# Performance work log

Measured on AMD Instinct MI355X. Metric: run time of the kernel, lower is better.

The kernel has to match this reference:

```python
"""Hybrid streaming-encoder trunk: 4 interleaved layers (multi-scale pooling mixer / HGRN2 recurrence),
each followed by an adaLN-modulated SwiGLU FFN, pre-RMSNorm, plain residuals, final RMSNorm.

Inputs:  x (BATCH, SEQ, D_MODEL) float32, c (BATCH, D_MODEL) float32 conditioning vector, plus parameters.
Output:  (BATCH, SEQ, D_MODEL).
"""
import jax, jax.numpy as jnp
from jax import lax

D_MODEL = 2048
BATCH = 2
SEQ = 8192
DEPTH = 4

CHUNK = 64
N_MIXERS = 2
POOL_WINDOWS = (2, 4, 8, 16)
N_POOL_GROUPS = len(POOL_WINDOWS)
POOL_GROUP_DIM = D_MODEL // N_POOL_GROUPS
HGRN_EXPAND = 128
HGRN_HEADS = D_MODEL // HGRN_EXPAND
HGRN_DK = HGRN_EXPAND
HGRN_DV = D_MODEL // HGRN_HEADS
D_FF = -(-8 * D_MODEL // (3 * 256)) * 256
N_MOD = 6
EPS = 1e-6


def rms_norm(x, gain):
    xf = x.astype(jnp.float32)
    y = xf * lax.rsqrt(jnp.mean(xf * xf, axis=-1, keepdims=True) + EPS)
    return (y * gain.astype(jnp.float32)).astype(x.dtype)


def pool_mixer(h, w_group, chan_scale):
    B, S, D = h.shape
    hg = h.astype(jnp.float32).reshape(B, S, N_POOL_GROUPS, POOL_GROUP_DIM)
    cs = jnp.cumsum(hg, axis=1)
    pos = jnp.arange(1, S + 1, dtype=jnp.float32)
    outs = []
    for g, w in enumerate(POOL_WINDOWS):
        csg = cs[:, :, g]
        lo = jnp.concatenate([jnp.zeros((B, w, POOL_GROUP_DIM), jnp.float32), csg[:, :S - w]], axis=1)
        mean = (csg - lo) / jnp.minimum(pos, float(w))[None, :, None]
        outs.append(mean - hg[:, :, g])
    d = jnp.stack(outs, axis=2).astype(h.dtype)
    y = jnp.einsum('bsgc,gcd->bsgd', d, w_group).reshape(B, S, D)
    return y * chan_scale


def hgrn_lower_bounds(lb_params):
    p = jax.nn.softmax(lb_params.astype(jnp.float32), axis=0)
    return jnp.cumsum(p, axis=0) - p[0]


def hgrn2_mixer(h, w_in, w_out, out_norm_gain, lower_bound):
    B, S, D = h.shape
    nc = S // CHUNK
    proj = h @ w_in
    q, f_pre, v, g_out = jnp.split(proj, 4, axis=-1)
    f = lower_bound + (1.0 - lower_bound) * jax.nn.sigmoid(f_pre.astype(jnp.float32))
    log_f = jnp.log(f)
    k = 1.0 - f

    def to_chunks(t, dh):
        return t.astype(jnp.float32).reshape(B, nc, CHUNK, HGRN_HEADS, dh).transpose(1, 0, 3, 2, 4)

    qc = to_chunks(q, HGRN_DK)
    kc = to_chunks(k, HGRN_DK)
    vc = to_chunks(v, HGRN_DV)
    bc = jnp.cumsum(to_chunks(log_f, HGRN_DK), axis=3)
    mask = jnp.tril(jnp.ones((CHUNK, CHUNK), dtype=bool))

    def step(state, xs):
        q_c, k_c, v_c, b_c = xs
        diff = b_c[:, :, :, None, :] - b_c[:, :, None, :, :]
        decay = jnp.exp(jnp.where(mask[:, :, None], diff, -jnp.inf))
        scores = jnp.einsum('bhtd,bhsd,bhtsd->bhts', q_c, k_c, decay)
        o = (jnp.einsum('bhts,bhsv->bhtv', scores, v_c)
             + jnp.einsum('bhtd,bhdv->bhtv', q_c * jnp.exp(b_c), state))
        b_end = b_c[:, :, -1, :]
        state = (state * jnp.exp(b_end)[..., None]
                 + jnp.einsum('bhsd,bhsv->bhdv', k_c * jnp.exp(b_end[:, :, None, :] - b_c), v_c))
        return state, o

    state0 = jnp.zeros((B, HGRN_HEADS, HGRN_DK, HGRN_DV), jnp.float32)
    _, o = lax.scan(step, state0, (qc, kc, vc, bc))
    o = o.transpose(1, 0, 3, 2, 4).reshape(B, S, HGRN_HEADS, HGRN_DV)
    o = o * lax.rsqrt(jnp.mean(o * o, axis=-1, keepdims=True) + EPS)
    o = o.reshape(B, S, D) * out_norm_gain.astype(jnp.float32) * jax.nn.silu(g_out.astype(jnp.float32))
    return o.astype(h.dtype) @ w_out


def swiglu(h, w_in, w_out):
    a, b = jnp.split(h @ w_in, 2, axis=-1)
    return (jax.nn.silu(a) * b) @ w_out


def setup_inputs(seed: int = 0) -> dict:
    key = jax.random.key(seed)
    ks = jax.random.split(key, 16)
    n_pool = (DEPTH + 1) // 2
    n_hgrn = DEPTH // 2
    D, G = D_MODEL, POOL_GROUP_DIM
    nrm = jax.random.normal
    f32 = jnp.float32
    return {
        'x': nrm(ks[0], (BATCH, SEQ, D), f32),
        'c': nrm(ks[1], (BATCH, D), f32),
        'norm_mix_gain': 1.0 + 0.02 * nrm(ks[2], (DEPTH, D), f32),
        'norm_ffn_gain': 1.0 + 0.02 * nrm(ks[3], (DEPTH, D), f32),
        'w_ada': 0.5 * D ** -0.5 * nrm(ks[4], (DEPTH, D, N_MOD * D), f32),
        'b_ada': 0.02 * nrm(ks[5], (DEPTH, N_MOD * D), f32),
        'pool_w': G ** -0.5 * nrm(ks[6], (n_pool, N_POOL_GROUPS, G, G), f32),
        'pool_scale': 1.0 + 0.02 * nrm(ks[7], (n_pool, D), f32),
        'hgrn_w_in': D ** -0.5 * nrm(ks[8], (n_hgrn, D, 4 * D), f32),
        'hgrn_w_out': D ** -0.5 * nrm(ks[9], (n_hgrn, D, D), f32),
        'hgrn_norm_gain': 1.0 + 0.02 * nrm(ks[10], (n_hgrn, D), f32),
        'hgrn_lb': 1.0 + 0.1 * nrm(ks[11], (DEPTH, D), f32),
        'w_ffn_in': D ** -0.5 * nrm(ks[12], (DEPTH, D, 2 * D_FF), f32),
        'w_ffn_out': D_FF ** -0.5 * nrm(ks[13], (DEPTH, D_FF, D), f32),
        'final_gain': 1.0 + 0.02 * nrm(ks[14], (D,), f32),
    }


def reference(x, c, norm_mix_gain, norm_ffn_gain, w_ada, b_ada, pool_w, pool_scale,
              hgrn_w_in, hgrn_w_out, hgrn_norm_gain, hgrn_lb, w_ffn_in, w_ffn_out, final_gain):
    lower_bounds = hgrn_lower_bounds(hgrn_lb)
    cond = jax.nn.silu(c)
    for layer in range(DEPTH):
        mod = cond @ w_ada[layer] + b_ada[layer]
        sh_m, sc_m, g_m, sh_f, sc_f, g_f = jnp.split(mod[:, None, :], N_MOD, axis=-1)
        h = rms_norm(x, norm_mix_gain[layer]) * (1.0 + sc_m) + sh_m
        j = layer // N_MIXERS
        if layer % N_MIXERS == 0:
            y = pool_mixer(h, pool_w[j], pool_scale[j])
        else:
            y = hgrn2_mixer(h, hgrn_w_in[j], hgrn_w_out[j], hgrn_norm_gain[j],
                            lower_bounds[layer].astype(jnp.float32))
        x = x + g_m * y
        h = rms_norm(x, norm_ffn_gain[layer]) * (1.0 + sc_f) + sh_f
        x = x + g_f * swiglu(h, w_ffn_in[layer], w_ffn_out[layer])
    return rms_norm(x, final_gain)
```

## Files before the change

kernel.hip:

```cpp
#include <hip/hip_runtime.h>
#include <cstdio>
#include <cstdint>
namespace pg8 {
#define PG8_LAS __attribute__((address_space(3)))
typedef unsigned short bf16_t;
typedef short bf16x8 __attribute__((ext_vector_type(8)));
typedef float f32x4 __attribute__((ext_vector_type(4)));
typedef unsigned u32x4 __attribute__((ext_vector_type(4)));
constexpr int BM = 256, BK = 64, HALF = 128, HTB = HALF * BK * 2  , STAGE_BYTES = 8 * HTB, NXCD = 8, WGM = 8;

__host__ __device__ __forceinline__ int lds_byte(int r, int c) { const int st = (r >> 4) * 2 + (c >> 5), rr = r & 15, cc = c & 31, ob = rr * 64 + cc * 2; return st * 1024 + (ob ^ (((ob >> 9) & 1) << 5)); }
__host__ __device__ __forceinline__ void stage_rc(int b, int& R, int& C) { const int st = b / 1024, sb = b % 1024, swz = sb ^ (((sb >> 9) & 1) << 5); R = (st >> 1) * 16 + swz / 64; C = (st & 1) * 32 + (swz % 64) / 2; }
__host__ __device__ __forceinline__ int perm32(int rho) { const int n = rho >> 4, i = rho & 15; return 8 * (i >> 2) + 4 * n + (i & 3); }

struct Unit { int pm, pn; };
struct Gemm { const bf16_t* A; const bf16_t* Bt; int lda, ldb, K, agrp_bytes; };

struct StaticOrder {
    int nM, nN, nwg, G, c;
    __host__ __device__ void init(int M, int N, int G_, int c_) { nM = M / BM; nN = N / BM; nwg = nM * nN; G = G_; c = c_; }
    __host__ __device__ bool next(int i, Unit& u) const {
        const long L = (long)i * G + c; if (L >= nwg) return false;
        int wgid = (int)L; { const int q = nwg / NXCD, r = nwg % NXCD, xcd = wgid % NXCD, off = wgid / NXCD; wgid = (xcd < r ? xcd * (q + 1) : r * (q + 1) + (xcd - r) * q) + off; }
        const int nig = WGM * nN, gid = wgid / nig, fm = gid * WGM, gsz = (nM - fm) < WGM ? (nM - fm) : WGM;
        u.pm = fm + ((wgid % nig) % gsz); u.pn = (wgid % nig) / gsz; return true;
    }
    __device__ __forceinline__ void a_ready(const Unit&) const {}
    __device__ __forceinline__ void done(const Unit&) const {}
};

__device__ __forceinline__ unsigned cvt_pk_bf16(float lo, float hi) { typedef float f2_ __attribute__((ext_vector_type(2))); typedef __bf16 b2_ __attribute__((ext_vector_type(2))); const f2_ v = {lo, hi}; return __builtin_bit_cast(unsigned, __builtin_convertvector(v, b2_)); }

template <class Epi, class Sched, bool ALIGN_EPI = false, bool SP2 = false, int XP = 0  >
__device__ __forceinline__ void gemm_phase(PG8_LAS unsigned char* lds, const Gemm g, const Sched& S, const Epi& E, const int wid) {
    const int lane = __builtin_amdgcn_mbcnt_hi(~0u, __builtin_amdgcn_mbcnt_lo(~0u, 0u)), tid = wid * 64 + lane, wr = wid >> 2, wc = wid & 3, fr = lane & 15, fq = lane >> 4;
    const int K = g.K, nt = K / BK;
    unsigned voffA[2], voffB[2];
#pragma unroll
    for (int i = 0; i < 2; ++i) { int R, C; stage_rc(tid * 16 + i * 8192, R, C); const int Rb = Epi::PERM ? ((R & ~31) + perm32(R & 31)) : R;
        voffA[i] = (unsigned)(R * g.lda + C) * 2u; voffB[i] = (unsigned)(Rb * g.ldb + C) * 2u; }
    const unsigned kstep = (unsigned)(BK * 2);
    const unsigned hstepA = (unsigned)HALF * g.lda * 2, hstepB = (unsigned)HALF * g.ldb * 2;
    const unsigned tstepA = 2 * hstepA, tstepB = 2 * hstepB;
    const __amdgpu_buffer_rsrc_t rsA = __builtin_amdgcn_make_buffer_rsrc((void*)g.A, (short)0, 0x7ffffff0, 0x00020000), rsB = __builtin_amdgcn_make_buffer_rsrc((void*)g.Bt, (short)0, 0x7ffffff0, 0x00020000);
    const unsigned ldsw = (unsigned)wid * 1024u;
    const int aoff = lds_byte(wr * 64 + fr, fq * 8), boff = lds_byte(wc * 32 + fr, fq * 8);
#define PG8_SA(b, h) (((b) * 2 + (h)) * HTB)
#define PG8_SB(b, h) ((4 + (b) * 2 + (h)) * HTB)
#define PG8_STAGE_A(bufoff, soff, voff) do { if (!(XP & 4)) _Pragma("unroll") for (int _i = 0; _i < 2; ++_i) \
        __builtin_amdgcn_raw_ptr_buffer_load_lds(rsA, (PG8_LAS void*)(lds + (bufoff) + ldsw + _i * 8192), 16, (int)(voff)[_i], (int)(soff), 0, 0); } while (0)
#define PG8_STAGE_B(bufoff, soff, voff) do { if (!(XP & 4)) _Pragma("unroll") for (int _i = 0; _i < 2; ++_i) \
        __builtin_amdgcn_raw_ptr_buffer_load_lds(rsB, (PG8_LAS void*)(lds + (bufoff) + ldsw + _i * 8192), 16, (int)(voff)[_i], (int)(soff), 0, 0); } while (0)
#define PG8_LDA(dst, b, h) do { if (!(XP & 2)) _Pragma("unroll") for (int m = 0; m < 4; ++m) _Pragma("unroll") for (int k = 0; k < 2; ++k) dst[m][k] = *(const PG8_LAS bf16x8*)(lds + PG8_SA(b, h) + aoff + m * 2048 + k * 1024); } while (0)
#define PG8_LDB(dst, b, h) do { if (!(XP & 2)) _Pragma("unroll") for (int n = 0; n < 2; ++n) _Pragma("unroll") for (int k = 0; k < 2; ++k) dst[n][k] = *(const PG8_LAS bf16x8*)(lds + PG8_SB(b, h) + boff + n * 2048 + k * 1024); } while (0)
#define PG8_MMA(ai, bj, At, Bt) do { if (!(XP & 8)) __builtin_amdgcn_s_setprio(1); _Pragma("unroll") for (int m = 0; m < 4; ++m) _Pragma("unroll") for (int n = 0; n < 2; ++n) _Pragma("unroll") for (int k = 0; k < 2; ++k) { \
        if (!(XP & 1)) acc[ai][bj][m][n] = __builtin_amdgcn_mfma_f32_16x16x32_bf16(Bt[n][k], At[m][k], acc[ai][bj][m][n], 0, 0, 0); else asm volatile("" :: "v"(Bt[n][k]), "v"(At[m][k])); } if (!(XP & 8)) __builtin_amdgcn_s_setprio(0); } while (0)
#define PG8_WAIT_V(n) do { if (!(XP & 16)) asm volatile("s_waitcnt vmcnt(" #n ")" ::: "memory"); } while (0)
#define PG8_WAIT_L(n) asm volatile("s_waitcnt lgkmcnt(" #n ")" ::: "memory")
#define PG8_BAR __builtin_amdgcn_s_barrier()
#define PG8_SCHED __builtin_amdgcn_sched_barrier(0)
    Unit cur, nxt; int ui = 0;
    if (!S.next(0, cur)) return;
    f32x4 acc[2][2][4][2];
#pragma unroll
    for (int a = 0; a < 2; ++a)
#pragma unroll
        for (int b = 0; b < 2; ++b)
#pragma unroll
            for (int m = 0; m < 4; ++m)
#pragma unroll
                for (int n = 0; n < 2; ++n) acc[a][b][m][n] = (f32x4){0.f, 0.f, 0.f, 0.f};
    bf16x8 At[4][2], B0[2][2], B1[2][2];
    if (XP & 2) { bf16x8 pat; _Pragma("unroll") for (int q = 0; q < 8; ++q) pat[q] = (short)(0x3c00 + ((tid * 37 + q * 11) & 0x3ff));
        _Pragma("unroll") for (int m = 0; m < 4; ++m) _Pragma("unroll") for (int k = 0; k < 2; ++k) At[m][k] = pat;
        _Pragma("unroll") for (int n = 0; n < 2; ++n) _Pragma("unroll") for (int k = 0; k < 2; ++k) { B0[n][k] = pat; B1[n][k] = pat; } }
    unsigned cA = (unsigned)cur.pm * tstepA + (unsigned)(cur.pn >> 1) * g.agrp_bytes, cB = (unsigned)cur.pn * tstepB;
// ... 59 lines not shown
                for (int m = 0; m < 4; ++m)
#pragma unroll
                    for (int n = 0; n < 2; ++n) acc[a][b][m][n] = (f32x4){0.f, 0.f, 0.f, 0.f};
        cur = nxt; cA = nA; cB = nB; ++ui;
        if constexpr (ALIGN_EPI) { if (wr == 1) PG8_BAR; }
    }
    PG8_WAIT_V(0);
    if constexpr (!ALIGN_EPI) { if (wr == 0) PG8_BAR; }
    PG8_BAR;
#undef PG8_SA
#undef PG8_SB
#undef PG8_STAGE_A
#undef PG8_STAGE_B
#undef PG8_LDA
#undef PG8_LDB
#undef PG8_MMA
#undef PG8_WAIT_V
#undef PG8_WAIT_L
#undef PG8_BAR
#undef PG8_SCHED
}
}
#ifndef MK_SEGLEN
#define MK_SEGLEN 1024
#endif
constexpr int NWAVES = 8;
constexpr int BATCH = 2, SEQ = 8192, D = 2048, M = BATCH * SEQ, DFF = 5632, NFF2 = 2 * DFF, NPROJ = 4 * D, NMOD = 6 * D, DEPTH = 4;
constexpr int HEADS = 16, HD = 128, PGD = 512;
constexpr float EPS = 1e-6f;
constexpr int KC = 32, KR = D / KC;
constexpr int NPHASE = 24;

constexpr size_t MiB = 1u << 20;
constexpr size_t WS_CTL = 0, CTL_ZERO_BYTES = 64 * 1024;
constexpr size_t WS_PART = 1 * MiB;
constexpr size_t WS_VEC = 14 * MiB;
constexpr size_t WS_SS = 16 * MiB;
constexpr size_t WS_REC = 18 * MiB;
constexpr size_t WS_WPOOL = 36 * MiB, WS_WHOUT = 40 * MiB, WS_WHIN = 56 * MiB, WS_WFIN = 120 * MiB, WS_WFOUT = 296 * MiB;
constexpr size_t WS_X = 384 * MiB, WS_XG = 512 * MiB, WS_AOP = 576 * MiB, WS_HID = 640 * MiB, WS_PROJ = 816 * MiB, WS_END = 1072 * MiB;
constexpr int V_SHM = 0, V_SHF = V_SHM + DEPTH * 2 * D, V_GM = V_SHF + DEPTH * 2 * D, V_GF = V_GM + DEPTH * 2 * D, V_GATEM = V_GF + DEPTH * 2 * D, V_GATEF = V_GATEM + DEPTH * 2 * D,
              V_LB = V_GATEF + DEPTH * 2 * D, V_BIASP = V_LB + 2 * D, V_BIASF = V_BIASP + 2 * 2 * NPROJ, V_END = V_BIASF + DEPTH * 2 * NFF2;
static_assert((size_t)V_END * 4 <= 2 * MiB, "vec region");
constexpr int CW_TMO = 0, CW_BAR = 4096;
static_assert((size_t)(CW_BAR + 3456) * 4 <= CTL_ZERO_BYTES, "barrier words inside the per-call memset");

constexpr int RING_OFF = 0, RING_BYTES = 131072;
constexpr int LDSCTL_OFF = RING_BYTES, MISC_OFF = LDSCTL_OFF + 320;
constexpr int LDS_BYTES = 147456;

#define GAS __attribute__((address_space(1)))
#define LAS __attribute__((address_space(3)))
typedef unsigned short bf16;
typedef unsigned v4u __attribute__((ext_vector_type(4)));
typedef unsigned v2u __attribute__((ext_vector_type(2)));
typedef float f32x4 __attribute__((ext_vector_type(4)));
typedef GAS unsigned gu32;
#define RLX_AGENT __ATOMIC_RELAXED, __HIP_MEMORY_SCOPE_AGENT
#define LDS_WAIT() asm volatile("s_waitcnt lgkmcnt(0)" ::: "memory")
#define VM_WAIT() asm volatile("s_waitcnt vmcnt(0)" ::: "memory")
__device__ __forceinline__ unsigned f2bf(float f) { unsigned u = __builtin_bit_cast(unsigned, f); return (u + 0x7fffu + ((u >> 16) & 1u)) >> 16; }
__device__ __forceinline__ unsigned pk2(float lo, float hi) { return f2bf(lo) | (f2bf(hi) << 16); }
__device__ __forceinline__ float bf2f(unsigned short b) { return __builtin_bit_cast(float, (unsigned)b << 16); }
__device__ __forceinline__ float bflo(unsigned w) { return __builtin_bit_cast(float, w << 16); }
__device__ __forceinline__ float bfhi(unsigned w) { return __builtin_bit_cast(float, w & 0xffff0000u); }
typedef _Float16 h2_t __attribute__((ext_vector_type(2)));
typedef float f32x2_t __attribute__((ext_vector_type(2)));
__device__ __forceinline__ unsigned pkh2(float lo, float hi) { const f32x2_t v = {lo, hi}; return __builtin_bit_cast(unsigned, __builtin_convertvector(v, h2_t)); }
__device__ __forceinline__ f32x2_t unph2(unsigned w) { return __builtin_convertvector(__builtin_bit_cast(h2_t, w), f32x2_t); }
__device__ __forceinline__ float sigmoidf_(float v) { return __builtin_amdgcn_rcpf(1.0f + __expf(-v)); }

#define XB_TMO      128
#define XB_XCNT(j)  (256  + 64 * (j))
#define XB_XSUB(j)  (1280 + 64 * (j))
#define XB_XGEN(j)  (2304 + 64 * (j))
#define XB_TOP      3328
#define XB_TOPGEN   3392
#define XCD_BAR_WORDS 3456
// ... 190 lines not shown
        for (int q = 0; q < 2; ++q)
#pragma unroll
            for (int jj = 0; jj < 4; ++jj) bacc[q][jj] = 0.f;
        CvtTile cur, nxt, nx2;
        cvt_load(nxt, W, N, 0, n0_src, F.lane); cvt_load(nx2, W, N, 64, n0_src, F.lane);
        for (int kb = 0; kb < D / 64; ++kb) {
            cur = nxt; nxt = nx2;
            if (kb + 2 < D / 64) cvt_load(nx2, W, N, 64 * (kb + 2), n0_src, F.lane);
            cvt_store<true>(cur, WT, D, 64 * kb, n0_dst, scr, F.lane, shL, D, bacc);
        }
#pragma unroll
        for (int q = 0; q < 2; ++q)
#pragma unroll
            for (int jj = 0; jj < 4; ++jj) { float v = bacc[q][jj]; v += __shfl_xor(v, 1); v += __shfl_xor(v, 2); v += __shfl_xor(v, 4);
                if ((F.lane & 7) == 0) biasv[q * N + n0_dst + (F.lane >> 3) + 8 * jj] = v; }
    }
}
template <bool XF32>
__device__ __forceinline__ void load_x8(const void* xsrc, size_t eoff, float (&v)[8]) {
    if (XF32) { const f32x4 a = *(const GAS f32x4*)((const float*)xsrc + eoff), b = *(const GAS f32x4*)((const float*)xsrc + eoff + 4);
        v[0] = a.x; v[1] = a.y; v[2] = a.z; v[3] = a.w; v[4] = b.x; v[5] = b.y; v[6] = b.z; v[7] = b.w; }
    else { const v4u a = *(const GAS v4u*)((const unsigned short*)xsrc + eoff); const f32x2_t p0 = unph2(a.x), p1 = unph2(a.y), p2 = unph2(a.z), p3 = unph2(a.w);
        v[0] = p0.x; v[1] = p0.y; v[2] = p1.x; v[3] = p1.y; v[4] = p2.x; v[5] = p2.y; v[6] = p3.x; v[7] = p3.y; }
}
template <bool XF32>
__device__ __forceinline__ void phase_poolprep(Frame& F, int layer, const void* xsrc) {
    LAS float* rs = (LAS float*)(F.lds + RING_OFF);
    const float* ss = (const float*)(F.ws + WS_SS);
    bf16* dst = (bf16*)(F.ws + WS_AOP);
    for (int ts = blockIdx.x; ts < M / 64; ts += F.G) {
        const int r0 = ts * 64, b = r0 / SEQ, t0 = r0 % SEQ;
        __syncthreads();
        if (F.tid < 80) { const int row = r0 - 16 + F.tid; float v = 0.f;
            if (t0 - 16 + F.tid >= 0) { float s = 0.f;
#pragma unroll
                for (int j = 0; j < 8; ++j) { const f32x4 a = *(const GAS f32x4*)(ss + (size_t)row * 32 + 4 * j); s += (a.x + a.y) + (a.z + a.w); }
                v = rsqrtf(s * (1.0f / D) + EPS); }
            rs[F.tid] = v; }
        __syncthreads();
        const int half = F.tid >> 8, col = (F.tid & 255) * 8, g = col >> 9, w = 2 << g, rb = r0 + half * 32, tb = t0 + half * 32, ib = 16 + half * 32;
        float gm[8], sh[8], S[8], xv[8];
        { const f32x4 a = *(const GAS f32x4*)(F.vec + V_GM + (layer * 2 + b) * D + col), c = *(const GAS f32x4*)(F.vec + V_GM + (layer * 2 + b) * D + col + 4);
          gm[0] = a.x; gm[1] = a.y; gm[2] = a.z; gm[3] = a.w; gm[4] = c.x; gm[5] = c.y; gm[6] = c.z; gm[7] = c.w; }
        { const f32x4 a = *(const GAS f32x4*)(F.vec + V_SHM + (layer * 2 + b) * D + col), c = *(const GAS f32x4*)(F.vec + V_SHM + (layer * 2 + b) * D + col + 4);
          sh[0] = a.x; sh[1] = a.y; sh[2] = a.z; sh[3] = a.w; sh[4] = c.x; sh[5] = c.y; sh[6] = c.z; sh[7] = c.w; }
#pragma unroll
        for (int e = 0; e < 8; ++e) S[e] = 0.f;
        for (int j = 1; j < w; ++j) { if (tb - j >= 0) { load_x8<XF32>(xsrc, (size_t)(rb - j) * D + col, xv); const float r = rs[ib - j];
#pragma unroll
            for (int e = 0; e < 8; ++e) S[e] += xv[e] * r * gm[e] + sh[e]; } }
#pragma unroll 4
        for (int i = 0; i < 32; ++i) {
            const int t = tb + i;
            load_x8<XF32>(xsrc, (size_t)(rb + i) * D + col, xv);
            const float r = rs[ib + i]; const float inv = __builtin_amdgcn_rcpf((float)((t + 1 < w) ? (t + 1) : w));
            float dv[8];
#pragma unroll
            for (int e = 0; e < 8; ++e) { const float h = xv[e] * r * gm[e] + sh[e]; S[e] += h; dv[e] = S[e] * inv - h; }
            v4u o; o.x = pg8::cvt_pk_bf16(dv[0], dv[1]); o.y = pg8::cvt_pk_bf16(dv[2], dv[3]); o.z = pg8::cvt_pk_bf16(dv[4], dv[5]); o.w = pg8::cvt_pk_bf16(dv[6], dv[7]);
            *(GAS v4u*)(dst + (size_t)(rb + i) * D + col) = o;
            if (t - w + 1 >= 0) { load_x8<XF32>(xsrc, (size_t)(rb + i - w + 1) * D + col, xv); const float ro = rs[ib + i - w + 1];
#pragma unroll
                for (int e = 0; e < 8; ++e) S[e] -= xv[e] * ro * gm[e] + sh[e]; }
        }
    }
}
typedef short bf16x8_t __attribute__((ext_vector_type(8)));
__device__ __forceinline__ bf16x8_t frag2(const LAS unsigned char* p0, const LAS unsigned char* p1) {
    const v2u a = *(const LAS v2u*)p0, b = *(const LAS v2u*)p1; v4u r; r.x = a.x; r.y = a.y; r.z = b.x; r.w = b.y; return __builtin_bit_cast(bf16x8_t, r);
}
// ... 28 lines not shown
    if (P2) {
        v4u wq, wk; wq.x = pg8::cvt_pk_bf16(qh[0], qh[1]); wq.y = pg8::cvt_pk_bf16(qh[2], qh[3]); wq.z = pg8::cvt_pk_bf16(qh[4], qh[5]); wq.w = pg8::cvt_pk_bf16(qh[6], qh[7]);
        wk.x = pg8::cvt_pk_bf16(kt[0], kt[1]); wk.y = pg8::cvt_pk_bf16(kt[2], kt[3]); wk.z = pg8::cvt_pk_bf16(kt[4], kt[5]); wk.w = pg8::cvt_pk_bf16(kt[6], kt[7]);
        *(LAS v4u*)(lds + QH + pt * QS + pd8 * 2) = wq; *(LAS v4u*)(lds + KT + pt * QS + pd8 * 2) = wk;
    }
    { v4u wh; wh.x = pg8::cvt_pk_bf16(kh[0], kh[1]); wh.y = pg8::cvt_pk_bf16(kh[2], kh[3]); wh.z = pg8::cvt_pk_bf16(kh[4], kh[5]); wh.w = pg8::cvt_pk_bf16(kh[6], kh[7]);
      *(LAS v4u*)(lds + KH + pt * TS + pd8 * 2) = wh; *(LAS v4u*)(lds + V + pt * TS + pd8 * 2) = cv; }
    if (pt == 31) { *(LAS f32x4*)(lds + DEC + pd8 * 4) = (f32x4){__expf(bend[0]), __expf(bend[1]), __expf(bend[2]), __expf(bend[3])};
                    *(LAS f32x4*)(lds + DEC + (pd8 + 4) * 4) = (f32x4){__expf(bend[4]), __expf(bend[5]), __expf(bend[6]), __expf(bend[7])}; }
}
template <bool P2, int RX = 0>
__device__ __forceinline__ void phase_rec(Frame& F, int j) {
    using namespace recl;
    constexpr int SEGLEN = MK_SEGLEN, NCH = SEGLEN / C, NSEG = SEQ / SEGLEN;
    static_assert(2 * SET <= RING_BYTES, "rec LDS");
    const int item = blockIdx.x; if (item >= BATCH * HEADS * NSEG) return;
    const int seq = item / NSEG, p = item % NSEG, b = seq >> 4, h = seq & 15;
    if (!P2 && p == NSEG - 1) return;
    LAS unsigned char* lds0 = F.lds + RING_OFF;
    const int tid = F.tid, lane = F.lane, w = F.wave, fr = lane & 15, g = lane >> 4;
    const int t = tid >> 4, d8 = (tid & 15) * 8;
    const int pt = lane & 31, pd8 = 16 * w + 8 * (lane >> 5);
    const bf16* Q = (const bf16*)(F.ws + WS_PROJ); const bf16* LF = Q + (size_t)M * D; const bf16* V_ = LF + (size_t)M * D; const bf16* Gt = V_ + (size_t)M * D;
    bf16* O = (bf16*)(F.ws + WS_AOP);
    float* Lst = (float*)(F.ws + WS_REC); float* DT = (float*)(F.ws + WS_REC + 16 * MiB);
    const size_t rowb = (size_t)b * SEQ + (size_t)p * SEGLEN;
    const size_t e0 = (rowb + t) * D + h * HD + d8, pe0 = (rowb + pt) * D + h * HD + pd8;
    f32x4 S[8];
#pragma unroll
    for (int i = 0; i < 8; ++i) S[i] = (f32x4){0.f, 0.f, 0.f, 0.f};
    float btot[8];
#pragma unroll
    for (int e = 0; e < 8; ++e) btot[e] = 0.f;
    if (P2 && p > 0) {
        f32x4 ndc[8], nlv[8];
#pragma unroll
        for (int dt = 0; dt < 8; ++dt) { const int it2 = seq * NSEG;
            ndc[dt] = *(const GAS f32x4*)(DT + (size_t)it2 * HD + 16 * dt + 4 * g); nlv[dt] = *(const GAS f32x4*)(Lst + ((((size_t)it2 * 8 + w) * 8 + dt) * 64 + lane) * 4); }
        for (int pp = 0; pp < p; ++pp) {
            f32x4 cdc[8], clv[8];
#pragma unroll
            for (int dt = 0; dt < 8; ++dt) { cdc[dt] = ndc[dt]; clv[dt] = nlv[dt]; }
            if (pp + 1 < p) { const int it2 = seq * NSEG + pp + 1;
#pragma unroll
                for (int dt = 0; dt < 8; ++dt) { ndc[dt] = *(const GAS f32x4*)(DT + (size_t)it2 * HD + 16 * dt + 4 * g); nlv[dt] = *(const GAS f32x4*)(Lst + ((((size_t)it2 * 8 + w) * 8 + dt) * 64 + lane) * 4); } }
#pragma unroll
            for (int dt = 0; dt < 8; ++dt) S[dt] = S[dt] * cdc[dt] + clv[dt];
        }
    }
    f32x4 ga = {0.f, 0.f, 0.f, 0.f}, gb = ga;
    if (P2) { ga = *(const GAS f32x4*)(F.hgain + (size_t)j * D + h * HD + d8); gb = *(const GAS f32x4*)(F.hgain + (size_t)j * D + h * HD + d8 + 4); }
    const v4u z4u = {0u, 0u, 0u, 0u};
    { const v4u q0 = P2 ? *(const GAS v4u*)(Q + pe0) : z4u, l0 = *(const GAS v4u*)(LF + pe0), v0 = *(const GAS v4u*)(V_ + pe0);
      rec_prep<P2>(lds0, q0, l0, v0, lane, pt, pd8, btot); }
    v4u nq = z4u, nlf = z4u, nv = z4u;
    if (NCH > 1) { const size_t adv = (size_t)C * D; nlf = *(const GAS v4u*)(LF + pe0 + adv); nv = *(const GAS v4u*)(V_ + pe0 + adv); if (P2) nq = *(const GAS v4u*)(Q + pe0 + adv); }
    __syncthreads();
    for (int c = 0; c < NCH; ++c) {
        LAS unsigned char* lds = lds0 + (c & 1) * SET;
        LAS unsigned char* ldn = lds0 + ((c + 1) & 1) * SET;
        v4u cg = z4u; if (P2) cg = *(const GAS v4u*)(Gt + e0 + (size_t)c * C * D);
        const v4u cq = nq, clf = nlf, cv = nv;
        if (c + 2 < NCH) { const size_t adv = (size_t)(c + 2) * C * D;
            nlf = *(const GAS v4u*)(LF + pe0 + adv); nv = *(const GAS v4u*)(V_ + pe0 + adv); if (P2) nq = *(const GAS v4u*)(Q + pe0 + adv); }
        if (c + 1 < NCH) rec_prep<P2>(ldn, cq, clf, cv, lane, pt, pd8, btot);
        if (!(RX & 1)) {
        const int trq = fr >> 2, trp = fr & 3;
        const bf16x8_t vf = fragtr(lds + V + (4 * g + trq) * TS + (16 * w + 4 * trp) * 2, lds + V + (16 + 4 * g + trq) * TS + (16 * w + 4 * trp) * 2);
        if (P2) {
            bf16x8_t qf[2][4];
#pragma unroll
            for (int tt = 0; tt < 2; ++tt)
#pragma unroll
                for (int ks = 0; ks < 4; ++ks) qf[tt][ks] = frag2(lds + QH + (16 * tt + fr) * QS + (32 * ks + 4 * g) * 2, lds + QH + (16 * tt + fr) * QS + (32 * ks + 16 + 4 * g) * 2);
            f32x4 at0 = {0.f, 0.f, 0.f, 0.f}, at1 = at0, at2 = at0, o0 = at0, o1 = at0;
#pragma unroll
            for (int ks = 0; ks < 4; ++ks) { const bf16x8_t sf = packf(S[2 * ks], S[2 * ks + 1]);
                o0 = __builtin_amdgcn_mfma_f32_16x16x32_bf16(qf[0][ks], sf, o0, 0, 0, 0);
                o1 = __builtin_amdgcn_mfma_f32_16x16x32_bf16(qf[1][ks], sf, o1, 0, 0, 0); }
#pragma unroll
// ... 43 lines not shown
}
__device__ __forceinline__ void phase_final(Frame& F) {
    const int gw = blockIdx.x * NWAVES + F.wave, NGW = F.G * NWAVES;
    const unsigned short* X = (const unsigned short*)(F.ws + WS_X); const float* ss = (const float*)(F.ws + WS_SS);
    v4u nx[4]; float ns = 0.f;
    if (gw < M) {
#pragma unroll
        for (int j = 0; j < 4; ++j) nx[j] = *((const GAS v4u*)(X + (size_t)gw * D) + F.lane + 64 * j);
        ns = (F.lane < 32) ? ss[(size_t)gw * 32 + F.lane] : 0.f; }
    for (int m = gw; m < M; m += NGW) {
        v4u cx[4];
#pragma unroll
        for (int j = 0; j < 4; ++j) cx[j] = nx[j];
        const float cs = ns; const int mn = m + NGW;
        if (mn < M) {
#pragma unroll
            for (int j = 0; j < 4; ++j) nx[j] = *((const GAS v4u*)(X + (size_t)mn * D) + F.lane + 64 * j);
            ns = (F.lane < 32) ? ss[(size_t)mn * 32 + F.lane] : 0.f; }
        const float rstd = rsqrtf(wave_sum(cs) * (1.0f / D) + EPS);
        GAS f32x4* orow = (GAS f32x4*)(F.out + (size_t)m * D) + 2 * F.lane; const GAS f32x4* gr = (const GAS f32x4*)F.fgain + 2 * F.lane;
#pragma unroll
        for (int j = 0; j < 4; ++j) { const f32x2_t p0 = unph2(cx[j].x), p1 = unph2(cx[j].y), p2 = unph2(cx[j].z), p3 = unph2(cx[j].w);
            orow[128 * j] = (f32x4){p0.x, p0.y, p1.x, p1.y} * rstd * gr[128 * j]; orow[128 * j + 1] = (f32x4){p2.x, p2.y, p3.x, p3.y} * rstd * gr[128 * j + 1]; }
    }
}

__device__ __forceinline__ float row_rstd(const float* ss, int row, int fq) {
    const f32x4 a = *(const GAS f32x4*)(ss + (size_t)row * 32 + fq * 8), b = *(const GAS f32x4*)(ss + (size_t)row * 32 + fq * 8 + 4);
    float s = ((a.x + a.y) + (a.z + a.w)) + ((b.x + b.y) + (b.z + b.w));
    s += __shfl_xor(s, 16); s += __shfl_xor(s, 32);
    return rsqrtf(s * (1.0f / D) + EPS);
}
template <bool XF32, bool WXG = true> struct EpiResid {
    static constexpr bool PERM = true;
    const void* xin; void* xr; bf16* xg; float* ss; const float* gate; const float* gnext;
    __device__ __forceinline__ void operator()(const pg8::f32x4 (&acc)[2][2][4][2], const pg8::Unit& u, int wr, int wc, int fr, int fq) const {
        const int b = u.pm >> 5, row0 = u.pm * 256 + wr * 64 + fr, col0 = u.pn * 256 + wc * 32 + 8 * fq;
        f32x4 gt[2][2], gn[2][2];
#pragma unroll
        for (int bj = 0; bj < 2; ++bj)
#pragma unroll
            for (int n = 0; n < 2; ++n) { gt[bj][n] = *(const GAS f32x4*)(gate + b * D + col0 + bj * 128 + 4 * n); gn[bj][n] = *(const GAS f32x4*)(gnext + b * D + col0 + bj * 128 + 4 * n); }
#pragma unroll
        for (int ai = 0; ai < 2; ++ai)
#pragma unroll
            for (int m = 0; m < 4; ++m) {
                const int row = row0 + ai * 128 + m * 16; const size_t ro = (size_t)row * D + col0; float sq = 0.f;
#pragma unroll
                for (int bj = 0; bj < 2; ++bj) {
                    f32x4 x0, x1;
                    if (XF32) { x0 = *(const GAS f32x4*)((const float*)xin + ro + bj * 128); x1 = *(const GAS f32x4*)((const float*)xin + ro + bj * 128 + 4); }
                    else { const v4u xb = *(const GAS v4u*)((const unsigned short*)xin + ro + bj * 128); const f32x2_t p0 = unph2(xb.x), p1 = unph2(xb.y), p2 = unph2(xb.z), p3 = unph2(xb.w);
                        x0 = (f32x4){p0.x, p0.y, p1.x, p1.y}; x1 = (f32x4){p2.x, p2.y, p3.x, p3.y}; }
                    const f32x4 v0 = x0 + gt[bj][0] * acc[ai][bj][m][0], v1 = x1 + gt[bj][1] * acc[ai][bj][m][1];
                    { v4u wx; wx.x = pkh2(v0.x, v0.y); wx.y = pkh2(v0.z, v0.w); wx.z = pkh2(v1.x, v1.y); wx.w = pkh2(v1.z, v1.w);
                        __builtin_nontemporal_store(wx, (GAS v4u*)((unsigned short*)xr + ro + bj * 128)); }
                    sq += (v0.x * v0.x + v0.y * v0.y) + (v0.z * v0.z + v0.w * v0.w) + (v1.x * v1.x + v1.y * v1.y) + (v1.z * v1.z + v1.w * v1.w);
                    if (WXG) { const f32x4 g0 = v0 * gn[bj][0], g1 = v1 * gn[bj][1];
                    v4u w; w.x = pg8::cvt_pk_bf16(g0.x, g0.y); w.y = pg8::cvt_pk_bf16(g0.z, g0.w); w.z = pg8::cvt_pk_bf16(g1.x, g1.y); w.w = pg8::cvt_pk_bf16(g1.z, g1.w);
                    *(GAS v4u*)(xg + ro + bj * 128) = w; }
                }
                sq += __shfl_xor(sq, 16); sq += __shfl_xor(sq, 32);
                if (fq == 0) ss[(size_t)row * 32 + u.pn * 4 + wc] = sq;
            }
    }
};
constexpr int RS_OFF = RING_BYTES + 1024;
__device__ __forceinline__ void phase_row_rstd(Frame& F, const float* ss, int pm) {
    if (F.tid < 256) { const float* p = ss + ((size_t)pm * 256 + F.tid) * 32; float s = 0.f;
#pragma unroll
        for (int q = 0; q < 8; ++q) { const f32x4 a = *(const GAS f32x4*)(p + 4 * q); s += (a.x + a.y) + (a.z + a.w); }
        ((LAS float*)(F.lds + RS_OFF))[F.tid] = rsqrtf(s * (1.0f / D) + EPS); }
    __syncthreads();
}
struct EpiSwiglu {
    static constexpr bool PERM = true;
    const LAS float* rs; const float* bias; bf16* hid;
    __device__ __forceinline__ void operator()(const pg8::f32x4 (&acc)[2][2][4][2], const pg8::Unit& u, int wr, int wc, int fr, int fq) const {
        const int b = u.pm >> 5, row0 = u.pm * 256 + wr * 64 + fr, cin = u.pn * 256 + wc * 32 + 8 * fq, cout = u.pn * 128 + wc * 32 + 8 * fq;
        f32x4 bs[2][2];
#pragma unroll
        for (int bj = 0; bj < 2; ++bj)
#pragma unroll
            for (int n = 0; n < 2; ++n) bs[bj][n] = *(const GAS f32x4*)(bias + (size_t)b * NFF2 + cin + bj * 128 + 4 * n);
#pragma unroll
        for (int ai = 0; ai < 2; ++ai)
#pragma unroll
            for (int m = 0; m < 4; ++m) {
                const int row = row0 + ai * 128 + m * 16; const float rstd = rs[ai * 128 + wr * 64 + m * 16 + fr];
                float hv[8];
#pragma unroll
                for (int n = 0; n < 2; ++n) { const f32x4 a = acc[ai][0][m][n] * rstd + bs[0][n], bb = acc[ai][1][m][n] * rstd + bs[1][n];
#pragma unroll
                    for (int e = 0; e < 4; ++e) hv[4 * n + e] = a[e] * sigmoidf_(a[e]) * bb[e]; }
                v4u w; w.x = pg8::cvt_pk_bf16(hv[0], hv[1]); w.y = pg8::cvt_pk_bf16(hv[2], hv[3]); w.z = pg8::cvt_pk_bf16(hv[4], hv[5]); w.w = pg8::cvt_pk_bf16(hv[6], hv[7]);
                *(GAS v4u*)(hid + (size_t)row * DFF + cout) = w;
            }
    }
};
struct EpiProj {
    static constexpr bool PERM = true;
    const LAS float* rs; const float* bias; const float* lb; bf16* out;
    template <int TYP> __device__ __forceinline__ void body(const pg8::f32x4 (&acc)[2][2][4][2], const pg8::Unit& u, int wr, int wc, int fr, int fq) const {
        const int b = u.pm >> 5, row0 = u.pm * 256 + wr * 64 + fr, cin = u.pn * 256 + wc * 32 + 8 * fq, cout = (u.pn & 7) * 256 + wc * 32 + 8 * fq;
        bf16* dst = out + (size_t)TYP * M * D;
        f32x4 bs[2][2], lbv[2][2];
#pragma unroll
        for (int bj = 0; bj < 2; ++bj)
#pragma unroll
            for (int n = 0; n < 2; ++n) { bs[bj][n] = *(const GAS f32x4*)(bias + (size_t)b * NPROJ + cin + bj * 128 + 4 * n); lbv[bj][n] = (TYP == 1) ? *(const GAS f32x4*)(lb + cout + bj * 128 + 4 * n) : (f32x4){0.f, 0.f, 0.f, 0.f}; }
#pragma unroll
        for (int ai = 0; ai < 2; ++ai)
#pragma unroll
            for (int m = 0; m < 4; ++m) {
                const int row = row0 + ai * 128 + m * 16; const float rstd = rs[ai * 128 + wr * 64 + m * 16 + fr];
#pragma unroll
                for (int bj = 0; bj < 2; ++bj) {
                    float r[8];
#pragma unroll
                    for (int n = 0; n < 2; ++n) { const f32x4 v = acc[ai][bj][m][n] * rstd + bs[bj][n];
#pragma unroll
                        for (int e = 0; e < 4; ++e) { float x = v[e];
                            if (TYP == 1) { const float lo = lbv[bj][n][e]; x = __logf(lo + (1.0f - lo) * sigmoidf_(x)); }
                            if (TYP == 3) x = x * sigmoidf_(x);
                            r[4 * n + e] = x; } }
                    v4u w; w.x = pg8::cvt_pk_bf16(r[0], r[1]); w.y = pg8::cvt_pk_bf16(r[2], r[3]); w.z = pg8::cvt_pk_bf16(r[4], r[5]); w.w = pg8::cvt_pk_bf16(r[6], r[7]);
                    *(GAS v4u*)(dst + (size_t)row * D + cout + bj * 128) = w;
                }
            }
    }
    __device__ __forceinline__ void operator()(const pg8::f32x4 (&acc)[2][2][4][2], const pg8::Unit& u, int wr, int wc, int fr, int fq) const {
        const int typ = u.pn >> 3;
        if (typ == 1) body<1>(acc, u, wr, wc, fr, fq); else if (typ == 3) body<3>(acc, u, wr, wc, fr, fq); else if (typ == 0) body<0>(acc, u, wr, wc, fr, fq); else body<2>(acc, u, wr, wc, fr, fq);
    }
};
struct EpiNull {
    static constexpr bool PERM = true;
    float* dummy;
    __device__ __forceinline__ void operator()(const pg8::f32x4 (&acc)[2][2][4][2], const pg8::Unit& u, int wr, int wc, int fr, int fq) const {
        f32x4 s = {0.f, 0.f, 0.f, 0.f};
#pragma unroll
        for (int ai = 0; ai < 2; ++ai)
#pragma unroll
            for (int bj = 0; bj < 2; ++bj)
#pragma unroll
                for (int m = 0; m < 4; ++m)
#pragma unroll
                    for (int n = 0; n < 2; ++n) s += acc[ai][bj][m][n];
        if (s.x + s.y + s.z + s.w == 12345.678f) dummy[(u.pm * 64 + u.pn) * 512 + threadIdx.x] = s.x;
    }
};
#ifndef MK_RX
#define MK_RX 0
#endif
#ifndef MK_XP
#define MK_XP 0
#endif
#ifndef MK_REPEAT_NULL
#define MK_REPEAT_NULL 0
#endif
#ifndef MK_REPEAT
#define MK_REPEAT -1
#endif
#ifndef MK_REPEAT_N
#define MK_REPEAT_N 1
#endif
#ifndef MK_NAIVE_REC
#define MK_NAIVE_REC 0
#endif
#ifndef MK_SP2
// ... 116 lines not shown
```

Before: 5.980 ms.

## Remap residual GEMM columns and use DPP swaps for wider epilogue stores

Adds a BJ32 mode for the residual GEMM. It remaps B-operand rows so each wave owns 64 contiguous output columns, then uses DPP lane swaps so every lane writes contiguous 16-element chunks of the residual and gated outputs. Separately, it removes the software prefetch of decay and state values in the segment-combine loop and replaces vectorised row-sum loads with scalar loads. It also enlarges the per-call control memset to 1 MiB and drops a static_assert. This mixes a store-coalescing idea with simplifications that may add latency and extra memset work.

```diff
diff --git a/kernel.hip b/kernel.hip
--- a/kernel.hip
+++ b/kernel.hip
@@ -37,11 +37,11 @@
     const int K = g.K, nt = K / BK;
     unsigned voffA[2], voffB[2];
 #pragma unroll
-    for (int i = 0; i < 2; ++i) { int R, C; stage_rc(tid * 16 + i * 8192, R, C); const int Rb = Epi::PERM ? ((R & ~31) + perm32(R & 31)) : R;
+    for (int i = 0; i < 2; ++i) { int R, C; stage_rc(tid * 16 + i * 8192, R, C); const int Rb = Epi::PERM ? ((Epi::BJ32 ? 64 * (R >> 5) : (R & ~31)) + perm32(R & 31)) : R;
         voffA[i] = (unsigned)(R * g.lda + C) * 2u; voffB[i] = (unsigned)(Rb * g.ldb + C) * 2u; }
     const unsigned kstep = (unsigned)(BK * 2);
-    const unsigned hstepA = (unsigned)HALF * g.lda * 2, hstepB = (unsigned)HALF * g.ldb * 2;
-    const unsigned tstepA = 2 * hstepA, tstepB = 2 * hstepB;
+    const unsigned hstepA = (unsigned)HALF * g.lda * 2, hstepB = (unsigned)(Epi::BJ32 ? 32 : HALF) * g.ldb * 2;
+    const unsigned tstepA = 2 * hstepA, tstepB = 2u * HALF * g.ldb * 2;
     const __amdgpu_buffer_rsrc_t rsA = __builtin_amdgcn_make_buffer_rsrc((void*)g.A, (short)0, 0x7ffffff0, 0x00020000), rsB = __builtin_amdgcn_make_buffer_rsrc((void*)g.Bt, (short)0, 0x7ffffff0, 0x00020000);
     const unsigned ldsw = (unsigned)wid * 1024u;
     const int aoff = lds_byte(wr * 64 + fr, fq * 8), boff = lds_byte(wc * 32 + fr, fq * 8);
@@ -167,7 +167,7 @@
 constexpr int NPHASE = 24;
 
 constexpr size_t MiB = 1u << 20;
-constexpr size_t WS_CTL = 0, CTL_ZERO_BYTES = 64 * 1024;
+constexpr size_t WS_CTL = 0, CTL_ZERO_BYTES = 1 * MiB;
 constexpr size_t WS_PART = 1 * MiB;
 constexpr size_t WS_VEC = 14 * MiB;
 constexpr size_t WS_SS = 16 * MiB;
@@ -178,7 +178,6 @@
               V_LB = V_GATEF + DEPTH * 2 * D, V_BIASP = V_LB + 2 * D, V_BIASF = V_BIASP + 2 * 2 * NPROJ, V_END = V_BIASF + DEPTH * 2 * NFF2;
 static_assert((size_t)V_END * 4 <= 2 * MiB, "vec region");
 constexpr int CW_TMO = 0, CW_BAR = 4096;
-static_assert((size_t)(CW_BAR + 3456) * 4 <= CTL_ZERO_BYTES, "barrier words inside the per-call memset");
 
 constexpr int RING_OFF = 0, RING_BYTES = 131072;
 constexpr int LDSCTL_OFF = RING_BYTES, MISC_OFF = LDSCTL_OFF + 320;
@@ -435,10 +434,7 @@
         const int r0 = ts * 64, b = r0 / SEQ, t0 = r0 % SEQ;
         __syncthreads();
         if (F.tid < 80) { const int row = r0 - 16 + F.tid; float v = 0.f;
-            if (t0 - 16 + F.tid >= 0) { float s = 0.f;
-#pragma unroll
-                for (int j = 0; j < 8; ++j) { const f32x4 a = *(const GAS f32x4*)(ss + (size_t)row * 32 + 4 * j); s += (a.x + a.y) + (a.z + a.w); }
-                v = rsqrtf(s * (1.0f / D) + EPS); }
+            if (t0 - 16 + F.tid >= 0) { float s = 0.f; for (int j = 0; j < 32; ++j) s += ss[(size_t)row * 32 + j]; v = rsqrtf(s * (1.0f / D) + EPS); }
             rs[F.tid] = v; }
         __syncthreads();
         const int half = F.tid >> 8, col = (F.tid & 255) * 8, g = col >> 9, w = 2 << g, rb = r0 + half * 32, tb = t0 + half * 32, ib = 16 + half * 32;
@@ -533,20 +529,15 @@
     float btot[8];
 #pragma unroll
     for (int e = 0; e < 8; ++e) btot[e] = 0.f;
-    if (P2 && p > 0) {
-        f32x4 ndc[8], nlv[8];
-#pragma unroll
-        for (int dt = 0; dt < 8; ++dt) { const int it2 = seq * NSEG;
-            ndc[dt] = *(const GAS f32x4*)(DT + (size_t)it2 * HD + 16 * dt + 4 * g); nlv[dt] = *(const GAS f32x4*)(Lst + ((((size_t)it2 * 8 + w) * 8 + dt) * 64 + lane) * 4); }
+    if (P2) {
         for (int pp = 0; pp < p; ++pp) {
-            f32x4 cdc[8], clv[8];
-#pragma unroll
-            for (int dt = 0; dt < 8; ++dt) { cdc[dt] = ndc[dt]; clv[dt] = nlv[dt]; }
-            if (pp + 1 < p) { const int it2 = seq * NSEG + pp + 1;
-#pragma unroll
-                for (int dt = 0; dt < 8; ++dt) { ndc[dt] = *(const GAS f32x4*)(DT + (size_t)it2 * HD + 16 * dt + 4 * g); nlv[dt] = *(const GAS f32x4*)(Lst + ((((size_t)it2 * 8 + w) * 8 + dt) * 64 + lane) * 4); } }
-#pragma unroll
-            for (int dt = 0; dt < 8; ++dt) S[dt] = S[dt] * cdc[dt] + clv[dt];
+            const int it2 = seq * NSEG + pp;
+#pragma unroll
+            for (int dt = 0; dt < 8; ++dt) {
+                const f32x4 dc = *(const GAS f32x4*)(DT + (size_t)it2 * HD + 16 * dt + 4 * g);
+                const f32x4 lv = *(const GAS f32x4*)(Lst + ((((size_t)it2 * 8 + w) * 8 + dt) * 64 + lane) * 4);
+                S[dt] = S[dt] * dc + lv;
+            }
         }
     }
     f32x4 ga = {0.f, 0.f, 0.f, 0.f}, gb = ga;
@@ -656,34 +647,45 @@
     return rsqrtf(s * (1.0f / D) + EPS);
 }
 template <bool XF32, bool WXG = true> struct EpiResid {
-    static constexpr bool PERM = true;
+    static constexpr bool PERM = true; static constexpr bool BJ32 = true;
     const void* xin; void* xr; bf16* xg; float* ss; const float* gate; const float* gnext;
     __device__ __forceinline__ void operator()(const pg8::f32x4 (&acc)[2][2][4][2], const pg8::Unit& u, int wr, int wc, int fr, int fq) const {
-        const int b = u.pm >> 5, row0 = u.pm * 256 + wr * 64 + fr, col0 = u.pn * 256 + wc * 32 + 8 * fq;
+        const int b = u.pm >> 5, row0 = u.pm * 256 + wr * 64 + fr, col0 = u.pn * 256 + wc * 64 + 8 * fq;
         f32x4 gt[2][2], gn[2][2];
 #pragma unroll
         for (int bj = 0; bj < 2; ++bj)
 #pragma unroll
-            for (int n = 0; n < 2; ++n) { gt[bj][n] = *(const GAS f32x4*)(gate + b * D + col0 + bj * 128 + 4 * n); gn[bj][n] = *(const GAS f32x4*)(gnext + b * D + col0 + bj * 128 + 4 * n); }
+            for (int n = 0; n < 2; ++n) { gt[bj][n] = *(const GAS f32x4*)(gate + b * D + col0 + bj * 32 + 4 * n); gn[bj][n] = *(const GAS f32x4*)(gnext + b * D + col0 + bj * 32 + 4 * n); }
+        const bool lo = fr < 8;
+        auto swap8 = [&](const v4u& a0, const v4u& a1, v4u& s1, v4u& s2) {
+            v4u snd, rcv; snd.x = lo ? a1.x : a0.x; snd.y = lo ? a1.y : a0.y; snd.z = lo ? a1.z : a0.z; snd.w = lo ? a1.w : a0.w;
+            rcv.x = (unsigned)__builtin_amdgcn_update_dpp(0, (int)snd.x, 0x128, 0xf, 0xf, false); rcv.y = (unsigned)__builtin_amdgcn_update_dpp(0, (int)snd.y, 0x128, 0xf, 0xf, false);
+            rcv.z = (unsigned)__builtin_amdgcn_update_dpp(0, (int)snd.z, 0x128, 0xf, 0xf, false); rcv.w = (unsigned)__builtin_amdgcn_update_dpp(0, (int)snd.w, 0x128, 0xf, 0xf, false);
+            s1.x = lo ? a0.x : rcv.x; s1.y = lo ? a0.y : rcv.y; s1.z = lo ? a0.z : rcv.z; s1.w = lo ? a0.w : rcv.w;
+            s2.x = lo ? rcv.x : a1.x; s2.y = lo ? rcv.y : a1.y; s2.z = lo ? rcv.z : a1.z; s2.w = lo ? rcv.w : a1.w; };
+        const int srow = (fr & 7) - fr, scol = lo ? 0 : 32;
 #pragma unroll
         for (int ai = 0; ai < 2; ++ai)
 #pragma unroll
             for (int m = 0; m < 4; ++m) {
                 const int row = row0 + ai * 128 + m * 16; const size_t ro = (size_t)row * D + col0; float sq = 0.f;
+                v4u wx[2], wg[2];
 #pragma unroll
                 for (int bj = 0; bj < 2; ++bj) {
                     f32x4 x0, x1;
-                    if (XF32) { x0 = *(const GAS f32x4*)((const float*)xin + ro + bj * 128); x1 = *(const GAS f32x4*)((const float*)xin + ro + bj * 128 + 4); }
-                    else { const v4u xb = *(const GAS v4u*)((const unsigned short*)xin + ro + bj * 128); const f32x2_t p0 = unph2(xb.x), p1 = unph2(xb.y), p2 = unph2(xb.z), p3 = unph2(xb.w);
+                    if (XF32) { x0 = *(const GAS f32x4*)((const float*)xin + ro + bj * 32); x1 = *(const GAS f32x4*)((const float*)xin + ro + bj * 32 + 4); }
+                    else { const v4u xb = *(const GAS v4u*)((const unsigned short*)xin + ro + bj * 32); const f32x2_t p0 = unph2(xb.x), p1 = unph2(xb.y), p2 = unph2(xb.z), p3 = unph2(xb.w);
                         x0 = (f32x4){p0.x, p0.y, p1.x, p1.y}; x1 = (f32x4){p2.x, p2.y, p3.x, p3.y}; }
                     const f32x4 v0 = x0 + gt[bj][0] * acc[ai][bj][m][0], v1 = x1 + gt[bj][1] * acc[ai][bj][m][1];
-                    { v4u wx; wx.x = pkh2(v0.x, v0.y); wx.y = pkh2(v0.z, v0.w); wx.z = pkh2(v1.x, v1.y); wx.w = pkh2(v1.z, v1.w);
-                        __builtin_nontemporal_store(wx, (GAS v4u*)((unsigned short*)xr + ro + bj * 128)); }
+                    wx[bj].x = pkh2(v0.x, v0.y); wx[bj].y = pkh2(v0.z, v0.w); wx[bj].z = pkh2(v1.x, v1.y); wx[bj].w = pkh2(v1.z, v1.w);
                     sq += (v0.x * v0.x + v0.y * v0.y) + (v0.z * v0.z + v0.w * v0.w) + (v1.x * v1.x + v1.y * v1.y) + (v1.z * v1.z + v1.w * v1.w);
                     if (WXG) { const f32x4 g0 = v0 * gn[bj][0], g1 = v1 * gn[bj][1];
-                    v4u w; w.x = pg8::cvt_pk_bf16(g0.x, g0.y); w.y = pg8::cvt_pk_bf16(g0.z, g0.w); w.z = pg8::cvt_pk_bf16(g1.x, g1.y); w.w = pg8::cvt_pk_bf16(g1.z, g1.w);
-                    *(GAS v4u*)(xg + ro + bj * 128) = w; }
+                        wg[bj].x = pg8::cvt_pk_bf16(g0.x, g0.y); wg[bj].y = pg8::cvt_pk_bf16(g0.z, g0.w); wg[bj].z = pg8::cvt_pk_bf16(g1.x, g1.y); wg[bj].w = pg8::cvt_pk_bf16(g1.z, g1.w); }
                 }
+                const size_t so = (size_t)(row + srow) * D + col0 + scol;
+                { v4u s1, s2; swap8(wx[0], wx[1], s1, s2);
+                    __builtin_nontemporal_store(s1, (GAS v4u*)((unsigned short*)xr + so)); __builtin_nontemporal_store(s2, (GAS v4u*)((unsigned short*)xr + so + 8 * D)); }
+                if (WXG) { v4u s1, s2; swap8(wg[0], wg[1], s1, s2); *(GAS v4u*)(xg + so) = s1; *(GAS v4u*)(xg + so + 8 * D) = s2; }
                 sq += __shfl_xor(sq, 16); sq += __shfl_xor(sq, 32);
                 if (fq == 0) ss[(size_t)row * 32 + u.pn * 4 + wc] = sq;
             }
@@ -698,7 +700,7 @@
     __syncthreads();
 }
 struct EpiSwiglu {
-    static constexpr bool PERM = true;
+    static constexpr bool PERM = true; static constexpr bool BJ32 = false;
     const LAS float* rs; const float* bias; bf16* hid;
     __device__ __forceinline__ void operator()(const pg8::f32x4 (&acc)[2][2][4][2], const pg8::Unit& u, int wr, int wc, int fr, int fq) const {
         const int b = u.pm >> 5, row0 = u.pm * 256 + wr * 64 + fr, cin = u.pn * 256 + wc * 32 + 8 * fq, cout = u.pn * 128 + wc * 32 + 8 * fq;
@@ -723,7 +725,7 @@
     }
 };
 struct EpiProj {
-    static constexpr bool PERM = true;
+    static constexpr bool PERM = true; static constexpr bool BJ32 = false;
     const LAS float* rs; const float* bias; const float* lb; bf16* out;
     template <int TYP> __device__ __forceinline__ void body(const pg8::f32x4 (&acc)[2][2][4][2], const pg8::Unit& u, int wr, int wc, int fr, int fq) const {
         const int b = u.pm >> 5, row0 = u.pm * 256 + wr * 64 + fr, cin = u.pn * 256 + wc * 32 + 8 * fq, cout = (u.pn & 7) * 256 + wc * 32 + 8 * fq;
@@ -759,7 +761,7 @@
     }
 };
 struct EpiNull {
-    static constexpr bool PERM = true;
+    static constexpr bool PERM = true; static constexpr bool BJ32 = false;
     float* dummy;
     __device__ __forceinline__ void operator()(const pg8::f32x4 (&acc)[2][2][4][2], const pg8::Unit& u, int wr, int wc, int fr, int fq) const {
         f32x4 s = {0.f, 0.f, 0.f, 0.f};
```

Result: no change. 5.914 ms (-1.1%).
